# Performance work log

Measured on AMD Instinct MI355X. Metric: run time of the kernel, lower is better.

Reference implementation:

```python
"""Hybrid decoder layer with parallel head groups (Hymba-style integration).

Inputs:
  x            (BATCH, SEQ, D_MODEL) float32 residual stream
  attn_norm    (DEPTH, D_MODEL)            RMSNorm gain before the mixer
  w_in         (DEPTH, D_MODEL, 3*MIX_WIDTH) single combined q/k/v projection for all head groups
  lambda_q1/k1/q2/k2 (DEPTH, HEAD_DIM)     differential-attention lambda re-parameterisation
  diff_subln   (DEPTH, 2*HEAD_DIM)         headwise RMSNorm gain of differential heads
  sb_subln     (DEPTH, HEAD_DIM)           headwise RMSNorm gain of stick-breaking heads
  w_out        (DEPTH, MIX_WIDTH, D_MODEL) single output projection over concatenated heads
  mlp_norm     (DEPTH, D_MODEL)            RMSNorm gain before the MLP
  w_up         (DEPTH, D_MODEL, D_FF)      squared-ReLU MLP up projection
  w_down       (DEPTH, D_FF, D_MODEL)      MLP down projection
  final_norm   (D_MODEL,)                  final RMSNorm gain
Output: (BATCH, SEQ, D_MODEL)
"""
import math
import jax, jax.numpy as jnp
from jax import lax
import numpy as np

D_MODEL = 1024
BATCH = 16
SEQ = 2048
DEPTH = 1

HEAD_DIM = 64
DIFF_WIDTH = D_MODEL // 2
N_DIFF_HEADS = DIFF_WIDTH // (2 * HEAD_DIM)
SB_WIDTH = D_MODEL - DIFF_WIDTH
N_SB_HEADS = SB_WIDTH // HEAD_DIM
MIX_WIDTH = DIFF_WIDTH + SB_WIDTH
D_FF = 4 * D_MODEL
Q_BLOCK = 128
EPS = 1e-6
LAMBDA_STD = 0.1


def rmsnorm(x, gain):
    xf = x.astype(jnp.float32)
    inv = lax.rsqrt(jnp.mean(xf * xf, axis=-1, keepdims=True) + EPS)
    return (xf * inv * gain.astype(jnp.float32)).astype(x.dtype)


def lambda_init_fn(layer_idx):
    return 0.8 - 0.6 * math.exp(-0.3 * layer_idx)


def alibi_slopes(n_heads):
    return jnp.asarray([2.0 ** (-8.0 * (h + 1) / n_heads) for h in range(n_heads)], dtype=jnp.float32)


def diff_attn_block(q1, q2, k1, k2, v, lam, slopes, q0):
    tq, tk = q1.shape[2], k1.shape[2]
    qpos = q0 + jnp.arange(tq)
    kpos = jnp.arange(tk)
    dist = (qpos[:, None] - kpos[None, :]).astype(jnp.float32)
    causal = dist >= 0
    bias = -slopes[:, None, None] * dist
    scale = 1.0 / math.sqrt(HEAD_DIM)

    def probs(q, k):
        s = jnp.einsum('bhqd,bhkd->bhqk', q, k).astype(jnp.float32) * scale + bias
        s = jnp.where(causal, s, -jnp.inf)
        return jax.nn.softmax(s, axis=-1)

    a = probs(q1, k1) - lam * probs(q2, k2)
    return jnp.einsum('bhqk,bhkd->bhqd', a.astype(v.dtype), v)


def stick_breaking_block(q, k, v, q0):
    tq, tk = q.shape[2], k.shape[2]
    qpos = q0 + jnp.arange(tq)
    kpos = jnp.arange(tk)
    strict = kpos[None, :] < qpos[:, None]
    z = jnp.einsum('bhqd,bhkd->bhqk', q, k).astype(jnp.float32) * (1.0 / math.sqrt(HEAD_DIM))
    log_beta = jax.nn.log_sigmoid(z)
    log_om = jnp.where(strict, jax.nn.log_sigmoid(-z), 0.0)
    later = lax.cumsum(log_om, axis=3, reverse=True) - log_om
    w = jnp.where(strict, jnp.exp(log_beta + later), 0.0)
    return jnp.einsum('bhqk,bhkd->bhqd', w.astype(v.dtype), v)


def to_heads(t, n_heads, dim):
    b, s, _ = t.shape
    return t.reshape(b, s, n_heads, dim).transpose(0, 2, 1, 3)


def hybrid_mixer(h, w_in, lq1, lk1, lq2, lk2, diff_g, sb_g, w_out, layer_idx):
    b, s, _ = h.shape
    proj = jnp.einsum('bsd,de->bse', h, w_in)
    dq, dk, dv, sq, sk, sv = jnp.split(
        proj, np.cumsum([DIFF_WIDTH, DIFF_WIDTH, DIFF_WIDTH, SB_WIDTH, SB_WIDTH])[:].tolist(), axis=-1)
    dq = to_heads(dq, 2 * N_DIFF_HEADS, HEAD_DIM)
    dk = to_heads(dk, 2 * N_DIFF_HEADS, HEAD_DIM)
    q1, q2 = dq[:, 0::2], dq[:, 1::2]
    k1, k2 = dk[:, 0::2], dk[:, 1::2]
    dv = to_heads(dv, N_DIFF_HEADS, 2 * HEAD_DIM)
    sq = to_heads(sq, N_SB_HEADS, HEAD_DIM)
    sk = to_heads(sk, N_SB_HEADS, HEAD_DIM)
    sv = to_heads(sv, N_SB_HEADS, HEAD_DIM)

    lam_init = lambda_init_fn(layer_idx)
    lam = (jnp.exp(jnp.sum(lq1.astype(jnp.float32) * lk1.astype(jnp.float32)))
           - jnp.exp(jnp.sum(lq2.astype(jnp.float32) * lk2.astype(jnp.float32)))
           + lam_init)
    slopes = alibi_slopes(N_DIFF_HEADS)

    diff_out, sb_out = [], []
    for i in range(s // Q_BLOCK):
        q0 = i * Q_BLOCK
        qe = q0 + Q_BLOCK
        diff_out.append(diff_attn_block(q1[:, :, q0:qe], q2[:, :, q0:qe], k1[:, :, :qe], k2[:, :, :qe],
                                        dv[:, :, :qe], lam, slopes, q0))
        sb_out.append(stick_breaking_block(sq[:, :, q0:qe], sk[:, :, :qe], sv[:, :, :qe], q0))
    diff_o = jnp.concatenate(diff_out, axis=2)
    sb_o = jnp.concatenate(sb_out, axis=2)

    diff_o = rmsnorm(diff_o, diff_g) * (1.0 - lam_init)
    sb_o = rmsnorm(sb_o, sb_g)
    diff_o = diff_o.transpose(0, 2, 1, 3).reshape(b, s, DIFF_WIDTH)
    sb_o = sb_o.transpose(0, 2, 1, 3).reshape(b, s, SB_WIDTH)
    mixed = jnp.concatenate([diff_o, sb_o], axis=-1)
    return jnp.einsum('bse,ed->bsd', mixed, w_out)


def setup_inputs(seed: int = 0) -> dict:
    key = jax.random.key(seed)
    ks = jax.random.split(key, 14)
    f32 = jnp.float32
    n = jax.random.normal
    return {
        "x": n(ks[0], (BATCH, SEQ, D_MODEL), f32),
        "attn_norm": 1.0 + 0.02 * n(ks[1], (DEPTH, D_MODEL), f32),
        "w_in": n(ks[2], (DEPTH, D_MODEL, 3 * MIX_WIDTH), f32) * D_MODEL ** -0.5,
        "lambda_q1": LAMBDA_STD * n(ks[3], (DEPTH, HEAD_DIM), f32),
        "lambda_k1": LAMBDA_STD * n(ks[4], (DEPTH, HEAD_DIM), f32),
        "lambda_q2": LAMBDA_STD * n(ks[5], (DEPTH, HEAD_DIM), f32),
        "lambda_k2": LAMBDA_STD * n(ks[6], (DEPTH, HEAD_DIM), f32),
        "diff_subln": 1.0 + 0.02 * n(ks[7], (DEPTH, 2 * HEAD_DIM), f32),
        "sb_subln": 1.0 + 0.02 * n(ks[8], (DEPTH, HEAD_DIM), f32),
        "w_out": n(ks[9], (DEPTH, MIX_WIDTH, D_MODEL), f32) * MIX_WIDTH ** -0.5,
        "mlp_norm": 1.0 + 0.02 * n(ks[10], (DEPTH, D_MODEL), f32),
        "w_up": n(ks[11], (DEPTH, D_MODEL, D_FF), f32) * D_MODEL ** -0.5,
        "w_down": n(ks[12], (DEPTH, D_FF, D_MODEL), f32) * D_FF ** -0.5,
        "final_norm": 1.0 + 0.02 * n(ks[13], (D_MODEL,), f32),
    }


def reference(x, attn_norm, w_in, lambda_q1, lambda_k1, lambda_q2, lambda_k2, diff_subln, sb_subln,
              w_out, mlp_norm, w_up, w_down, final_norm):
    h = x
    for l in range(DEPTH):
        a = rmsnorm(h, attn_norm[l])
        h = h + hybrid_mixer(a, w_in[l], lambda_q1[l], lambda_k1[l], lambda_q2[l], lambda_k2[l],
                             diff_subln[l], sb_subln[l], w_out[l], l)
        m = rmsnorm(h, mlp_norm[l])
        u = jnp.square(jax.nn.relu(jnp.einsum('bsd,df->bsf', m, w_up[l])))
        h = h + jnp.einsum('bsf,fd->bsd', u, w_down[l])
    return rmsnorm(h, final_norm)
```

## Files before the change

kernel.hip:

```cpp
#include <hip/hip_runtime.h>
#include <hip/hip_cooperative_groups.h>
#include <cstdio>
#include <cstdint>
namespace cg = cooperative_groups;
namespace pg8 {
#define PG8_LAS __attribute__((address_space(3)))
typedef unsigned short bf16_t;
typedef short bf16x8 __attribute__((ext_vector_type(8)));
typedef float f32x4 __attribute__((ext_vector_type(4)));
typedef unsigned u32x4 __attribute__((ext_vector_type(4)));
constexpr int BM = 256, BK = 64, HALF = 128, HTB = HALF * BK * 2  , STAGE_BYTES = 8 * HTB, NXCD = 8, WGM = 8;

__host__ __device__ __forceinline__ int lds_byte(int r, int c) { const int st = (r >> 4) * 2 + (c >> 5), rr = r & 15, cc = c & 31, ob = rr * 64 + cc * 2; return st * 1024 + (ob ^ (((ob >> 9) & 1) << 5)); }
__host__ __device__ __forceinline__ void stage_rc(int b, int& R, int& C) { const int st = b / 1024, sb = b % 1024, swz = sb ^ (((sb >> 9) & 1) << 5); R = (st >> 1) * 16 + swz / 64; C = (st & 1) * 32 + (swz % 64) / 2; }
__host__ __device__ __forceinline__ int perm32(int rho) { const int n = rho >> 4, i = rho & 15; return 8 * (i >> 2) + 4 * n + (i & 3); }

struct Unit { int pm, pn; };
struct Gemm { const bf16_t* A; const bf16_t* Bt; int M, N, K; };

struct StaticOrder {
    int nM, nN, nwg, G, c;
    __host__ __device__ void init(int M, int N, int G_, int c_) { nM = M / BM; nN = N / BM; nwg = nM * nN; G = G_; c = c_; }
    __host__ __device__ bool next(int i, Unit& u) const {
        const long L = (long)i * G + c; if (L >= nwg) return false;
        int wgid = (int)L; { const int q = nwg / NXCD, r = nwg % NXCD, xcd = wgid % NXCD, off = wgid / NXCD; wgid = (xcd < r ? xcd * (q + 1) : r * (q + 1) + (xcd - r) * q) + off; }
        const int nig = WGM * nN, gid = wgid / nig, fm = gid * WGM, gsz = (nM - fm) < WGM ? (nM - fm) : WGM;
        u.pm = fm + ((wgid % nig) % gsz); u.pn = (wgid % nig) / gsz; return true;
    }
    __device__ __forceinline__ void a_ready(const Unit&) const {}
    __device__ __forceinline__ void done(const Unit&) const {}
};

__device__ __forceinline__ unsigned cvt_pk_bf16(float lo, float hi) { unsigned r; asm volatile("v_cvt_pk_bf16_f32 %0, %1, %2" : "=v"(r) : "v"(lo), "v"(hi)); return r; }
typedef unsigned u32x2 __attribute__((ext_vector_type(2)));
struct EpiBf16Plain {
    static constexpr bool PERM = true, AFTER_DRAIN = false;
    bf16_t* O; int ldc;
    __device__ __forceinline__ void operator()(const f32x4 (&acc)[2][2][4][2], const Unit& u, int wr, int wc, int fr, int fq) const {
        const int row0 = u.pm * BM + wr * 64 + fr; const int col0 = u.pn * BM + wc * 32 + 8 * fq;
#pragma unroll
        for (int ai = 0; ai < 2; ++ai)
#pragma unroll
            for (int m = 0; m < 4; ++m) { bf16_t* rowp = O + (size_t)(row0 + ai * HALF + m * 16) * ldc + col0;
#pragma unroll
                for (int bj = 0; bj < 2; ++bj) { const f32x4 v0 = acc[ai][bj][m][0], v1 = acc[ai][bj][m][1];
                    u32x4 w; w.x = cvt_pk_bf16(v0[0], v0[1]); w.y = cvt_pk_bf16(v0[2], v0[3]); w.z = cvt_pk_bf16(v1[0], v1[1]); w.w = cvt_pk_bf16(v1[2], v1[3]);
                    *(u32x4*)(rowp + bj * HALF) = w; } }
    }
};
struct EpiSqRelu {
    static constexpr bool PERM = true, AFTER_DRAIN = false;
    bf16_t* O; int ldc; const float* ss;
    __device__ __forceinline__ void operator()(const f32x4 (&acc)[2][2][4][2], const Unit& u, int wr, int wc, int fr, int fq) const {
        const int row0 = u.pm * BM + wr * 64 + fr; const int col0 = u.pn * BM + wc * 32 + 8 * fq;
#pragma unroll
        for (int ai = 0; ai < 2; ++ai)
#pragma unroll
            for (int m = 0; m < 4; ++m) { const int row = row0 + ai * HALF + m * 16; bf16_t* rowp = O + (size_t)row * ldc + col0;
                const float sv = __hip_atomic_load(ss + row, __ATOMIC_RELAXED, __HIP_MEMORY_SCOPE_AGENT);
                const float inv = rsqrtf(sv * (1.0f / 1024.0f) + 1e-6f), inv2 = inv * inv;
#pragma unroll
                for (int bj = 0; bj < 2; ++bj) { f32x4 v0 = acc[ai][bj][m][0], v1 = acc[ai][bj][m][1];
#pragma unroll
                    for (int e = 0; e < 4; ++e) { const float a = fmaxf(v0[e], 0.f), b = fmaxf(v1[e], 0.f); v0[e] = a * a * inv2; v1[e] = b * b * inv2; }
                    u32x4 w; w.x = cvt_pk_bf16(v0[0], v0[1]); w.y = cvt_pk_bf16(v0[2], v0[3]); w.z = cvt_pk_bf16(v1[0], v1[1]); w.w = cvt_pk_bf16(v1[2], v1[3]);
                    *(u32x4*)(rowp + bj * HALF) = w; } }
    }
};
struct EpiResid {
    static constexpr bool PERM = false, AFTER_DRAIN = false;
    const float* base; float* out; bf16_t* ob; float* ss; int ldc;
    __device__ __forceinline__ void operator()(const f32x4 (&acc)[2][2][4][2], const Unit& u, int wr, int wc, int fr, int fq) const {
        const int col0 = u.pn * BM + wc * 32 + 4 * fq;
#pragma unroll
        for (int ai = 0; ai < 2; ++ai)
#pragma unroll
            for (int m = 0; m < 4; ++m) { const int r = u.pm * BM + ai * HALF + wr * 64 + m * 16 + fr; const size_t off = (size_t)r * ldc + col0; float s = 0.f;
#pragma unroll
                for (int bj = 0; bj < 2; ++bj)
#pragma unroll
                    for (int n = 0; n < 2; ++n) { const f32x4 bs = *(const f32x4*)(base + off + bj * HALF + n * 16); const f32x4 o = bs + acc[ai][bj][m][n];
                        *(f32x4*)(out + off + bj * HALF + n * 16) = o; s += (o[0] * o[0] + o[1] * o[1]) + (o[2] * o[2] + o[3] * o[3]);
                        if (ob) { u32x2 w; w.x = cvt_pk_bf16(o[0], o[1]); w.y = cvt_pk_bf16(o[2], o[3]); *(u32x2*)(ob + off + bj * HALF + n * 16) = w; } }
                s += __shfl_xor(s, 16); s += __shfl_xor(s, 32);
                if (fq == 0) (void)__hip_atomic_fetch_add(ss + r, s, __ATOMIC_RELAXED, __HIP_MEMORY_SCOPE_AGENT); }
    }
};

template <class Epi, class Sched, bool ALIGN_EPI = false, bool SP2 = false>
__device__ __forceinline__ void gemm_phase(PG8_LAS unsigned char* lds, const Gemm g, const Sched& S, const Epi& E) {
    const int tid = threadIdx.x, wid = __builtin_amdgcn_readfirstlane(tid >> 6), lane = tid & 63, wr = wid >> 2, wc = wid & 3, fr = lane & 15, fq = lane >> 4;
    const int K = g.K, nt = K / BK;
    unsigned voffA[2], voffB[2];
#pragma unroll
    for (int i = 0; i < 2; ++i) { int R, C; stage_rc(tid * 16 + i * 8192, R, C); const int Rb = Epi::PERM ? ((R & ~31) + perm32(R & 31)) : R;
        voffA[i] = (unsigned)(R * K + C) * 2u; voffB[i] = (unsigned)(Rb * K + C) * 2u; }
    const size_t kstep = (size_t)(BK * 2);
    const size_t hstep = (size_t)HALF * K * 2;
    const size_t tstep = 2 * hstep;
    const unsigned ldsw = (unsigned)wid * 1024u;
    const int aoff = lds_byte(wr * 64 + fr, fq * 8), boff = lds_byte(wc * 32 + fr, fq * 8);
#define PG8_SA(b, h) (((b) * 2 + (h)) * HTB)
#define PG8_SB(b, h) ((4 + (b) * 2 + (h)) * HTB)
#define PG8_STAGE(bufoff, gbase, voff) do { _Pragma("unroll") for (int _i = 0; _i < 2; ++_i) \
        __builtin_amdgcn_global_load_lds((const unsigned*)((const char*)(gbase) + (voff)[_i]), (PG8_LAS unsigned*)(lds + (bufoff) + ldsw + _i * 8192), 16, 0, 0); } while (0)
#define PG8_LDA(dst, b, h) do { _Pragma("unroll") for (int m = 0; m < 4; ++m) _Pragma("unroll") for (int k = 0; k < 2; ++k) dst[m][k] = *(const PG8_LAS bf16x8*)(lds + PG8_SA(b, h) + aoff + m * 2048 + k * 1024); } while (0)
#define PG8_LDB(dst, b, h) do { _Pragma("unroll") for (int n = 0; n < 2; ++n) _Pragma("unroll") for (int k = 0; k < 2; ++k) dst[n][k] = *(const PG8_LAS bf16x8*)(lds + PG8_SB(b, h) + boff + n * 2048 + k * 1024); } while (0)
#define PG8_MMA(ai, bj, At, Bt) do { __builtin_amdgcn_s_setprio(1); _Pragma("unroll") for (int m = 0; m < 4; ++m) _Pragma("unroll") for (int n = 0; n < 2; ++n) _Pragma("unroll") for (int k = 0; k < 2; ++k) \
        acc[ai][bj][m][n] = __builtin_amdgcn_mfma_f32_16x16x32_bf16(Bt[n][k], At[m][k], acc[ai][bj][m][n], 0, 0, 0); __builtin_amdgcn_s_setprio(0); } while (0)
#define PG8_WAIT_V(n) asm volatile("s_waitcnt vmcnt(" #n ")" ::: "memory")
#define PG8_WAIT_L(n) asm volatile("s_waitcnt lgkmcnt(" #n ")" ::: "memory")
#define PG8_BAR __builtin_amdgcn_s_barrier()
#define PG8_SCHED __builtin_amdgcn_sched_barrier(0)
    Unit cur, nxt; int ui = 0;
    if (!S.next(0, cur)) return;
    f32x4 acc[2][2][4][2];
#pragma unroll
    for (int a = 0; a < 2; ++a)
#pragma unroll
        for (int b = 0; b < 2; ++b)
#pragma unroll
            for (int m = 0; m < 4; ++m)
#pragma unroll
                for (int n = 0; n < 2; ++n) acc[a][b][m][n] = (f32x4){0.f, 0.f, 0.f, 0.f};
    bf16x8 At[4][2], B0[2][2], B1[2][2];
    const char* cA = (const char*)g.A + (size_t)cur.pm * tstep; const char* cB = (const char*)g.Bt + (size_t)cur.pn * tstep;
    S.a_ready(cur);
    if constexpr (SP2) {
        PG8_STAGE(PG8_SB(0, 0), cB, voffB); PG8_STAGE(PG8_SB(0, 1), cB + hstep, voffB); PG8_STAGE(PG8_SA(0, 0), cA, voffA); PG8_STAGE(PG8_SA(0, 1), cA + hstep, voffA);
        if (wr == 1) PG8_BAR;
        PG8_WAIT_V(2); PG8_BAR;
        PG8_STAGE(PG8_SB(1, 0), cB + kstep, voffB); PG8_STAGE(PG8_SA(1, 0), cA + kstep, voffA); PG8_STAGE(PG8_SB(1, 1), cB + hstep + kstep, voffB);
        PG8_WAIT_V(6); PG8_BAR;
    } else {
        PG8_STAGE(PG8_SB(0, 0), cB, voffB); PG8_STAGE(PG8_SA(0, 0), cA, voffA); PG8_STAGE(PG8_SB(0, 1), cB + hstep, voffB); PG8_STAGE(PG8_SA(0, 1), cA + hstep, voffA);
        if (wr == 1) PG8_BAR;
        PG8_WAIT_V(4); PG8_BAR;
        PG8_STAGE(PG8_SB(1, 0), cB + kstep, voffB); PG8_STAGE(PG8_SA(1, 0), cA + kstep, voffA); PG8_STAGE(PG8_SB(1, 1), cB + hstep + kstep, voffB);
        PG8_WAIT_V(6); PG8_BAR;
    }
    for (;;) {
        const bool has_next = S.next(ui + 1, nxt);
        const char* nA = has_next ? (const char*)g.A + (size_t)nxt.pm * tstep : cA; const char* nB = has_next ? (const char*)g.Bt + (size_t)nxt.pn * tstep : cB;
        for (int t = 0; t < nt; t += 2) {
            const bool last = (t == nt - 2);
            const char* a1 = cA + (size_t)(t + 1) * kstep;
            const char* a2 = last ? nA : cA + (size_t)(t + 2) * kstep; const char* b2 = last ? nB : cB + (size_t)(t + 2) * kstep;
            const char* a3 = a2 + kstep; const char* b3 = b2 + kstep;
            if (last && has_next) S.a_ready(nxt);
            if constexpr (SP2) {
            PG8_LDB(B0, 0, 0); PG8_LDB(B1, 0, 1); PG8_SCHED; PG8_LDA(At, 0, 0); PG8_STAGE(PG8_SA(1, 1), a1 + hstep, voffA);
            PG8_WAIT_V(8); PG8_WAIT_L(0); PG8_BAR; PG8_MMA(0, 0, At, B0); PG8_MMA(0, 1, At, B1); PG8_BAR; PG8_SCHED;
            PG8_LDA(At, 0, 1); PG8_STAGE(PG8_SB(0, 0), b2, voffB); PG8_STAGE(PG8_SB(0, 1), b2 + hstep, voffB); PG8_STAGE(PG8_SA(0, 0), a2, voffA);
            PG8_WAIT_V(8); PG8_WAIT_L(0); PG8_BAR; PG8_MMA(1, 0, At, B0); PG8_MMA(1, 1, At, B1); PG8_BAR; PG8_SCHED;
            PG8_LDB(B0, 1, 0); PG8_LDB(B1, 1, 1); PG8_SCHED; PG8_LDA(At, 1, 0); PG8_STAGE(PG8_SA(0, 1), a2 + hstep, voffA);
            PG8_WAIT_V(8); PG8_WAIT_L(0); PG8_BAR; PG8_MMA(0, 0, At, B0); PG8_MMA(0, 1, At, B1); PG8_BAR; PG8_SCHED;
            PG8_LDA(At, 1, 1); PG8_STAGE(PG8_SB(1, 0), b3, voffB); PG8_STAGE(PG8_SB(1, 1), b3 + hstep, voffB); PG8_STAGE(PG8_SA(1, 0), a3, voffA);
            PG8_WAIT_V(8); PG8_WAIT_L(0); PG8_BAR; PG8_MMA(1, 0, At, B0); PG8_MMA(1, 1, At, B1); PG8_BAR; PG8_SCHED;
            } else {
            PG8_LDB(B0, 0, 0); PG8_SCHED; PG8_LDA(At, 0, 0); PG8_STAGE(PG8_SA(1, 1), a1 + hstep, voffA);
            PG8_WAIT_L(8); PG8_BAR; PG8_WAIT_L(0); PG8_MMA(0, 0, At, B0); PG8_BAR; PG8_SCHED;
            PG8_LDB(B1, 0, 1); PG8_STAGE(PG8_SB(0, 0), b2, voffB);
            PG8_BAR; PG8_WAIT_L(0); PG8_MMA(0, 1, At, B1); PG8_BAR;
            PG8_LDA(At, 0, 1); PG8_STAGE(PG8_SA(0, 0), a2, voffA);
            PG8_BAR; PG8_WAIT_L(0); PG8_MMA(1, 0, At, B0); PG8_BAR; PG8_SCHED;
            PG8_STAGE(PG8_SB(0, 1), b2 + hstep, voffB);
            PG8_WAIT_V(6); PG8_BAR; PG8_MMA(1, 1, At, B1); PG8_BAR;
            PG8_LDB(B0, 1, 0); PG8_SCHED; PG8_LDA(At, 1, 0); PG8_STAGE(PG8_SA(0, 1), a2 + hstep, voffA);
            PG8_WAIT_L(8); PG8_BAR; PG8_WAIT_L(0); PG8_MMA(0, 0, At, B0); PG8_BAR; PG8_SCHED;
            PG8_LDB(B1, 1, 1); PG8_STAGE(PG8_SB(1, 0), b3, voffB);
            PG8_BAR; PG8_WAIT_L(0); PG8_MMA(0, 1, At, B1); PG8_BAR;
            PG8_LDA(At, 1, 1); PG8_STAGE(PG8_SA(1, 0), a3, voffA);
            PG8_BAR; PG8_WAIT_L(0); PG8_MMA(1, 0, At, B0); PG8_BAR; PG8_SCHED;
            PG8_STAGE(PG8_SB(1, 1), b3 + hstep, voffB);
            PG8_WAIT_V(6); PG8_BAR; PG8_MMA(1, 1, At, B1); PG8_BAR;
            }
        }
        if constexpr (ALIGN_EPI) { if (wr == 0) PG8_BAR; }
        if constexpr (!Epi::AFTER_DRAIN) { E(acc, cur, wr, wc, fr, fq); S.done(cur); }
        if (!has_next) break;
#pragma unroll
        for (int a = 0; a < 2; ++a)
#pragma unroll
            for (int b = 0; b < 2; ++b)
#pragma unroll
                for (int m = 0; m < 4; ++m)
#pragma unroll
                    for (int n = 0; n < 2; ++n) acc[a][b][m][n] = (f32x4){0.f, 0.f, 0.f, 0.f};
        cur = nxt; cA = nA; cB = nB; ++ui;
        if constexpr (ALIGN_EPI) { if (wr == 1) PG8_BAR; }
    }
    PG8_WAIT_V(0);
    if constexpr (!ALIGN_EPI) { if (wr == 0) PG8_BAR; }
    PG8_BAR;
    if constexpr (Epi::AFTER_DRAIN) { E.fused(acc, cur, wr, wc, fr, fq, lds, wid, lane); S.done(cur); }
#undef PG8_SA
#undef PG8_SB
#undef PG8_STAGE
#undef PG8_LDA
#undef PG8_LDB
#undef PG8_MMA
#undef PG8_WAIT_V
#undef PG8_WAIT_L
#undef PG8_BAR
#undef PG8_SCHED
}
}
#ifndef PG8_SP2
#define PG8_SP2 true
#endif
#ifndef PG8_ALIGN
#define PG8_ALIGN true
#endif
constexpr int NWAVES = 8;
constexpr int BATCH = 16, SEQ = 2048, D = 1024, FF = 4096, NPROJ = 3072;
constexpr int M = BATCH * SEQ;
constexpr float EPS = 1e-6f;
constexpr int C_DQ = 0, C_DK = 512, C_DV = 1024, C_SQ = 1536, C_SK = 2048, C_SV = 2560;
constexpr size_t MiB = 1u << 20;
constexpr size_t WS_CTL = 0, CTL_ZERO_BYTES = 1 * MiB;
constexpr size_t WS_SS1 = 0, WS_SS2 = 256 * 1024;
constexpr size_t WS_WQKV = 2 * MiB, WS_WO = 8 * MiB, WS_W1 = 10 * MiB, WS_W2 = 18 * MiB;
constexpr size_t WS_XN = 32 * MiB;
constexpr size_t WS_PROJ = 96 * MiB;
constexpr size_t WS_MIX = 288 * MiB;
constexpr size_t WS_U = 96 * MiB;
constexpr size_t WS_END = 352 * MiB;
constexpr int RING_OFF = 0, RING_BYTES = 131072;
constexpr int LDS_BYTES = 147456;

#define GAS __attribute__((address_space(1)))
#define LAS __attribute__((address_space(3)))
typedef unsigned short bf16;
typedef unsigned v4u __attribute__((ext_vector_type(4)));
typedef float f32x4 __attribute__((ext_vector_type(4)));
#define LDS_WAIT() asm volatile("s_waitcnt lgkmcnt(0)" ::: "memory")
__device__ __forceinline__ unsigned f2bf(float f) { unsigned u = __builtin_bit_cast(unsigned, f); return (u + 0x7fffu + ((u >> 16) & 1u)) >> 16; }
__device__ __forceinline__ unsigned pk2(float lo, float hi) { return f2bf(lo) | (f2bf(hi) << 16); }
__device__ __forceinline__ float bflo(unsigned w) { return __builtin_bit_cast(float, w << 16); }
__device__ __forceinline__ float bfhi(unsigned w) { return __builtin_bit_cast(float, w & 0xffff0000u); }

struct Frame {
    LAS unsigned char* lds;
    int tid, lane, wave, vcu, G;
};
__device__ __forceinline__ float wave_sum(float v) {
#pragma unroll
    for (int o = 1; o < 64; o <<= 1) v += __shfl_xor(v, o);
    return v;
}
__device__ __forceinline__ void p0_transpose_item(const float* W, int K, int N, bf16* WT, const float* ks, LAS float* scr, int item, int lane) {
    const int nblk = N / 32, kb = item / nblk, nb = item % nblk, k0 = 64 * kb, n0 = 32 * nb;
#pragma unroll 8
    for (int i = 0; i < 32; ++i) { const int kk = 2 * i + (lane >> 5); float v = W[(size_t)(k0 + kk) * N + n0 + (lane & 31)]; if (ks) v *= ks[k0 + kk]; scr[kk * 33 + (lane & 31)] = v; }
    LDS_WAIT(); asm volatile("" ::: "memory");
    const int c = lane & 7;
#pragma unroll
    for (int j = 0; j < 4; ++j) { const int n = (lane >> 3) + 8 * j; const LAS float* s = scr + (8 * c) * 33 + n;
        v4u o; o.x = pk2(s[0 * 33], s[1 * 33]); o.y = pk2(s[2 * 33], s[3 * 33]); o.z = pk2(s[4 * 33], s[5 * 33]); o.w = pk2(s[6 * 33], s[7 * 33]);
        *(GAS v4u*)(WT + (size_t)(n0 + n) * K + k0 + 8 * c) = o; }
    LDS_WAIT(); asm volatile("" ::: "memory");
}
__device__ __forceinline__ void rms_row_to_bf16(int lane, const float* xrow, const float* g, bf16* orow) {
    const GAS f32x4* xr = (const GAS f32x4*)xrow + lane; const GAS f32x4* gr = (const GAS f32x4*)g + lane;
    f32x4 v[4]; float s = 0.f;
#pragma unroll
    for (int j = 0; j < 4; ++j) { v[j] = xr[64 * j]; s += (v[j].x * v[j].x + v[j].y * v[j].y) + (v[j].z * v[j].z + v[j].w * v[j].w); }
    const float inv = rsqrtf(wave_sum(s) * (1.f / D) + EPS);
    GAS unsigned long long* o8 = (GAS unsigned long long*)orow + lane;
#pragma unroll
    for (int j = 0; j < 4; ++j) { const f32x4 gg = gr[64 * j];
        o8[64 * j] = (unsigned long long)pk2(v[j].x * inv * gg.x, v[j].y * inv * gg.y) | ((unsigned long long)pk2(v[j].z * inv * gg.z, v[j].w * inv * gg.w) << 32); }
}
struct Args { const float* in[14]; float* out; unsigned char* ws; int ph_lo, ph_hi, coop, pad; };

__device__ __forceinline__ void p0_prologue(Frame& F, const Args& a) {
    LAS float* scr = (LAS float*)(F.lds + RING_OFF + F.wave * 16384);
    const int gw = F.vcu * NWAVES + F.wave, NGW = F.G * NWAVES;
    unsigned char* ws = a.ws;
    constexpr int I_IN = (D / 64) * (NPROJ / 32), I_O = (D / 64) * (D / 32), I_1 = (D / 64) * (FF / 32), I_2 = (FF / 64) * (D / 32);
    constexpr int NITEMS = I_IN + I_O + I_1 + I_2;
    for (int it = gw; it < NITEMS; it += NGW) {
        int r = it;
        if (r < I_IN) { p0_transpose_item(a.in[2], D, NPROJ, (bf16*)(ws + WS_WQKV), nullptr, scr, r, F.lane); continue; } r -= I_IN;
        if (r < I_O) { p0_transpose_item(a.in[9], D, D, (bf16*)(ws + WS_WO), nullptr, scr, r, F.lane); continue; } r -= I_O;
        if (r < I_1) { p0_transpose_item(a.in[11], D, FF, (bf16*)(ws + WS_W1), a.in[10], scr, r, F.lane); continue; } r -= I_1;
        p0_transpose_item(a.in[12], FF, D, (bf16*)(ws + WS_W2), nullptr, scr, r, F.lane);
    }
    for (int m = gw; m < M; m += NGW) rms_row_to_bf16(F.lane, a.in[0] + (size_t)m * D, a.in[1], (bf16*)(ws + WS_XN) + (size_t)m * D);
}
__device__ __forceinline__ void p6_final(Frame& F, const Args& a) {
    const int gw = F.vcu * NWAVES + F.wave, NGW = F.G * NWAVES;
    const float* ss2 = (const float*)(a.ws + WS_SS2); const GAS f32x4* gr = (const GAS f32x4*)a.in[13] + F.lane;
    f32x4 gg[4];
#pragma unroll
    for (int j = 0; j < 4; ++j) gg[j] = gr[64 * j];
    for (int m = gw; m < M; m += NGW) {
        const float inv = rsqrtf(__hip_atomic_load(ss2 + m, __ATOMIC_RELAXED, __HIP_MEMORY_SCOPE_AGENT) * (1.f / D) + EPS);
        GAS f32x4* o = (GAS f32x4*)(a.out + (size_t)m * D) + F.lane;
#pragma unroll
        for (int j = 0; j < 4; ++j) { f32x4 v = o[64 * j]; v = v * inv * gg[j]; o[64 * j] = v; }
    }
}
typedef unsigned u32x4g __attribute__((ext_vector_type(4)));
__device__ __forceinline__ float lam_of(const float* lq1, const float* lk1, const float* lq2, const float* lk2) {
    float s1 = 0.f, s2 = 0.f;
    for (int i = 0; i < 64; ++i) { s1 += lq1[i] * lk1[i]; s2 += lq2[i] * lk2[i]; }
    return __expf(s1) - __expf(s2) + 0.2f;
}
namespace mixer {
typedef short bf16x8 __attribute__((ext_vector_type(8)));
typedef short s16x4 __attribute__((ext_vector_type(4)));
typedef short v4i16_t __attribute__((ext_vector_type(4)));
typedef float f32x16 __attribute__((ext_vector_type(16)));
typedef unsigned u32x4 __attribute__((ext_vector_type(4)));
typedef unsigned u32x2 __attribute__((ext_vector_type(2)));
typedef float f32x2_t __attribute__((ext_vector_type(2))); typedef __bf16 bf16x2_t __attribute__((ext_vector_type(2)));
constexpr int KSTR = 144, KBUF = 64 * KSTR;
constexpr int VSTRD = 320, VBUFD = 64 * VSTRD;
constexpr int VSTRS = 192, VBUFS = 64 * VSTRS;
constexpr int OFF_K = 0, OFF_V = 2 * KBUF, OFF_CNT = OFF_V + 2 * VBUFD, OFF_O1 = OFF_CNT + 128;
static_assert(OFF_O1 + 65536 <= RING_BYTES, "mixer LDS map");
constexpr float LOG2E = 1.4426950408889634f, LN2 = 0.6931471805599453f;
__device__ __forceinline__ s16x4 vtr(const LAS unsigned char* p) { return __builtin_bit_cast(s16x4, __builtin_amdgcn_ds_read_tr16_b64_v4i16((LAS v4i16_t*)p)); }
__device__ __forceinline__ unsigned cvtpk(float lo, float hi) { f32x2_t v = {lo, hi}; bf16x2_t b = __builtin_convertvector(v, bf16x2_t); return __builtin_bit_cast(unsigned, b); }
__device__ __forceinline__ float xhalf(float v) { return __shfl_xor(v, 32); }
#define CROW(r) (((r) & 3) + 8 * ((r) >> 2))
__device__ __forceinline__ void qk_tile(f32x16& p0, f32x16& p1, const LAS unsigned char* Kt, const bf16x8 (&qr)[4], int r32, int hi) {
    const LAS unsigned char* kb = Kt + r32 * KSTR + hi * 16;
#pragma unroll
    for (int r = 0; r < 16; ++r) { p0[r] = 0.f; p1[r] = 0.f; }
#pragma unroll
    for (int d0 = 0; d0 < 4; ++d0) {
        const bf16x8 a0 = *(const LAS bf16x8*)(kb + d0 * 32), a1 = *(const LAS bf16x8*)(kb + 32 * KSTR + d0 * 32);
        p0 = __builtin_amdgcn_mfma_f32_32x32x16_bf16(a0, qr[d0], p0, 0, 0, 0); p1 = __builtin_amdgcn_mfma_f32_32x32x16_bf16(a1, qr[d0], p1, 0, 0, 0); }
}
template <int NB, int VSTR> __device__ __forceinline__ void pv_tile(f32x16 (&o)[NB], const LAS unsigned char* vb, const f32x16& p0, const f32x16& p1) {
    u32x4 pw[4];
#pragma unroll
    for (int e = 0; e < 4; ++e) { pw[0][e] = cvtpk(p0[2 * e], p0[2 * e + 1]); pw[1][e] = cvtpk(p0[8 + 2 * e], p0[9 + 2 * e]); pw[2][e] = cvtpk(p1[2 * e], p1[2 * e + 1]); pw[3][e] = cvtpk(p1[8 + 2 * e], p1[9 + 2 * e]); }
#pragma unroll
    for (int ks = 0; ks < 4; ++ks)
#pragma unroll
        for (int nb = 0; nb < NB; ++nb) {
            const s16x4 lo = vtr(vb + (ks * 16) * VSTR + nb * 64), hh = vtr(vb + (ks * 16 + 8) * VSTR + nb * 64);
            const bf16x8 vf = {lo[0], lo[1], lo[2], lo[3], hh[0], hh[1], hh[2], hh[3]};
            o[nb] = __builtin_amdgcn_mfma_f32_32x32x16_bf16(vf, __builtin_bit_cast(bf16x8, pw[ks]), o[nb], 0, 0, 0); }
}
__device__ __forceinline__ void diff_unit(LAS unsigned char* lds, const bf16* proj, bf16* mixo, int b, int h, int qb, float lam, const float* g) {
    const int tid = threadIdx.x, lane = tid & 63, r32 = lane & 31, hi = lane >> 5, wid = __builtin_amdgcn_readfirstlane(tid >> 6);
    const size_t rowb = (size_t)b * SEQ; const int q0 = qb * 256, qw0 = q0 + wid * 32, qpos = qw0 + r32, NT = (q0 + 256) / 64;
    const float slope2 = exp2f(-2.f * (float)(h + 1)) * LOG2E, C2 = 0.125f * LOG2E;
    const int krow = tid >> 3, kch = tid & 7, vrow = tid >> 4, vch = tid & 15;
    const int vlane = (4 * (lane >> 5) + ((lane & 15) >> 2)) * VSTRD + (16 * ((lane >> 4) & 1) + 4 * (lane & 3)) * 2;
    LAS unsigned* o1s = (LAS unsigned*)(lds + OFF_O1) + wid * 2048 + lane;
    f32x16 o[4];
    for (int map = 0; map < 2; ++map) {
        const bf16* Qp = proj + (rowb + qpos) * NPROJ + C_DQ + h * 128 + map * 64;
        const bf16* Kb = proj + rowb * NPROJ + C_DK + h * 128 + map * 64 + (size_t)krow * NPROJ + kch * 8;
        const bf16* Vb = proj + rowb * NPROJ + C_DV + h * 128 + (size_t)vrow * NPROJ + vch * 8;
        bf16x8 qr[4];
#pragma unroll
        for (int d0 = 0; d0 < 4; ++d0) qr[d0] = *(const bf16x8*)(Qp + 16 * d0 + 8 * hi);
#pragma unroll
        for (int nb = 0; nb < 4; ++nb)
#pragma unroll
            for (int r = 0; r < 16; ++r) o[nb][r] = 0.f;
        float mref = -1e30f, l = 0.f;
        u32x4 kreg = *(const u32x4*)(Kb), vreg0 = *(const u32x4*)(Vb), vreg1 = *(const u32x4*)(Vb + (size_t)32 * NPROJ);
        __syncthreads();
        *(LAS u32x4*)(lds + OFF_K + krow * KSTR + kch * 16) = kreg; *(LAS u32x4*)(lds + OFF_V + vrow * VSTRD + vch * 16) = vreg0; *(LAS u32x4*)(lds + OFF_V + (vrow + 32) * VSTRD + vch * 16) = vreg1;
        __syncthreads();
        for (int t = 0; t < NT; ++t) {
            const int buf = t & 1;
            if (t + 1 < NT) { const size_t go = (size_t)(64 * (t + 1)) * NPROJ; kreg = *(const u32x4*)(Kb + go); vreg0 = *(const u32x4*)(Vb + go); vreg1 = *(const u32x4*)(Vb + go + (size_t)32 * NPROJ); }
            if (64 * t <= qw0) {
                f32x16 p0, p1;
                qk_tile(p0, p1, lds + OFF_K + buf * KBUF, qr, r32, hi);
                const int di = qpos - 64 * t - 4 * hi; const float bb = -slope2 * (float)di;
                const bool diag = (64 * t + 63 > qw0);
                float rm = -INFINITY;
#pragma unroll
                for (int r = 0; r < 16; ++r) {
                    p0[r] = __builtin_fmaf(p0[r], C2, __builtin_fmaf(slope2, (float)CROW(r), bb)); p1[r] = __builtin_fmaf(p1[r], C2, __builtin_fmaf(slope2, (float)(CROW(r) + 32), bb));
                    if (diag) { if (CROW(r) > di) p0[r] = -INFINITY; if (CROW(r) + 32 > di) p1[r] = -INFINITY; }
                    rm = fmaxf(rm, fmaxf(p0[r], p1[r])); }
                rm = fmaxf(rm, xhalf(rm));
                if (__any(rm > mref + 8.f)) {
                    const float mn = fmaxf(mref, rm), al = __builtin_amdgcn_exp2f(mref - mn); mref = mn; l *= al;
#pragma unroll
                    for (int nb = 0; nb < 4; ++nb)
#pragma unroll
                        for (int r = 0; r < 16; ++r) o[nb][r] *= al; }
                float ps = 0.f;
#pragma unroll
                for (int r = 0; r < 16; ++r) { p0[r] = __builtin_amdgcn_exp2f(p0[r] - mref); p1[r] = __builtin_amdgcn_exp2f(p1[r] - mref); ps += p0[r] + p1[r]; }
                l += ps;
                pv_tile<4, VSTRD>(o, lds + OFF_V + buf * VBUFD + vlane, p0, p1);
            }
            if (t + 1 < NT) { const int nb_ = buf ^ 1; *(LAS u32x4*)(lds + OFF_K + nb_ * KBUF + krow * KSTR + kch * 16) = kreg;
                *(LAS u32x4*)(lds + OFF_V + nb_ * VBUFD + vrow * VSTRD + vch * 16) = vreg0; *(LAS u32x4*)(lds + OFF_V + nb_ * VBUFD + (vrow + 32) * VSTRD + vch * 16) = vreg1; }
            __syncthreads();
        }
        const float lt = l + xhalf(l);
        if (map == 0) { const float rl = 1.f / lt;
#pragma unroll
            for (int nb = 0; nb < 4; ++nb)
#pragma unroll
                for (int k = 0; k < 8; ++k) o1s[(nb * 8 + k) * 64] = cvtpk(o[nb][2 * k] * rl, o[nb][2 * k + 1] * rl);
        } else { const float rl2 = lam / lt; float ssq = 0.f;
#pragma unroll
            for (int nb = 0; nb < 4; ++nb)
#pragma unroll
                for (int k = 0; k < 8; ++k) { const unsigned ow = o1s[(nb * 8 + k) * 64]; const float a = bflo(ow) - o[nb][2 * k] * rl2, c = bfhi(ow) - o[nb][2 * k + 1] * rl2; o[nb][2 * k] = a; o[nb][2 * k + 1] = c; ssq += a * a + c * c; }
            ssq += xhalf(ssq);
            const float inv = rsqrtf(ssq * (1.f / 128.f) + EPS) * 0.8f;
            bf16* orow = mixo + (rowb + qpos) * D + h * 128 + 4 * hi;
#pragma unroll
            for (int nb = 0; nb < 4; ++nb)
#pragma unroll
                for (int gq = 0; gq < 4; ++gq) { const int d = 32 * nb + 8 * gq; const f32x4 gv = *(const f32x4*)(g + d + 4 * hi);
                    u32x2 w; w.x = cvtpk(o[nb][4 * gq] * inv * gv[0], o[nb][4 * gq + 1] * inv * gv[1]); w.y = cvtpk(o[nb][4 * gq + 2] * inv * gv[2], o[nb][4 * gq + 3] * inv * gv[3]);
                    *(u32x2*)(orow + d) = w; }
        }
    }
}
__device__ __forceinline__ void sb_unit(LAS unsigned char* lds, const bf16* proj, bf16* mixo, int b, int h, int qb, const float* g) {
    const int tid = threadIdx.x, lane = tid & 63, r32 = lane & 31, hi = lane >> 5, wid = __builtin_amdgcn_readfirstlane(tid >> 6);
    const size_t rowb = (size_t)b * SEQ; const int q0 = qb * 256, qw0 = q0 + wid * 32, qpos = qw0 + r32, NT = (q0 + 256) / 64;
    const int krow = tid >> 3, kch = tid & 7;
    const int vlane = (4 * (lane >> 5) + ((lane & 15) >> 2)) * VSTRS + (16 * ((lane >> 4) & 1) + 4 * (lane & 3)) * 2;
    LAS int* cnt = (LAS int*)(lds + OFF_CNT);
    const bf16* Qp = proj + (rowb + qpos) * NPROJ + C_SQ + h * 64;
    const bf16* Kb = proj + rowb * NPROJ + C_SK + h * 64 + (size_t)krow * NPROJ + kch * 8;
    const bf16* Vb = proj + rowb * NPROJ + C_SV + h * 64 + (size_t)krow * NPROJ + kch * 8;
    bf16x8 qr[4];
#pragma unroll
    for (int d0 = 0; d0 < 4; ++d0) qr[d0] = *(const bf16x8*)(Qp + 16 * d0 + 8 * hi);
    f32x16 o[2];
#pragma unroll
    for (int nb = 0; nb < 2; ++nb)
#pragma unroll
        for (int r = 0; r < 16; ++r) o[nb][r] = 0.f;
    float R = 0.f; bool done = false;
    { const size_t go = (size_t)(64 * (NT - 1)) * NPROJ; u32x4 kreg = *(const u32x4*)(Kb + go), vreg = *(const u32x4*)(Vb + go);
      __syncthreads();
      if (tid < 32) cnt[tid] = 0;
      *(LAS u32x4*)(lds + OFF_K + krow * KSTR + kch * 16) = kreg; *(LAS u32x4*)(lds + OFF_V + krow * VSTRS + kch * 16) = vreg;
      __syncthreads(); }
    for (int it = 0; it < NT; ++it) {
        const int t = NT - 1 - it, buf = it & 1;
        u32x4 kreg, vreg;
        if (it + 1 < NT) { const size_t go = (size_t)(64 * (t - 1)) * NPROJ; kreg = *(const u32x4*)(Kb + go); vreg = *(const u32x4*)(Vb + go); }
        if (64 * t <= qw0 && !done) {
            f32x16 p0, p1, m0, m1;
            qk_tile(p0, p1, lds + OFF_K + buf * KBUF, qr, r32, hi);
            const int di = qpos - 64 * t - 4 * hi;
#pragma unroll
            for (int r = 0; r < 16; ++r) {
                const float z0 = p0[r] * 0.125f, z1 = p1[r] * 0.125f;
                const float e0 = __builtin_amdgcn_exp2f(-fabsf(z0) * LOG2E), e1 = __builtin_amdgcn_exp2f(-fabsf(z1) * LOG2E);
                const float ls0 = fminf(z0, 0.f) - __builtin_amdgcn_logf(1.f + e0) * LN2, ls1 = fminf(z1, 0.f) - __builtin_amdgcn_logf(1.f + e1) * LN2;
                const bool v0 = CROW(r) < di, v1 = CROW(r) + 32 < di;
                p0[r] = v0 ? ls0 : -INFINITY; p1[r] = v1 ? ls1 : -INFINITY;
                m0[r] = v0 ? ls0 - z0 : 0.f; m1[r] = v1 ? ls1 - z1 : 0.f; }
            float b0[4], b1[4], c0[4], c1[4];
#pragma unroll
            for (int gq = 0; gq < 4; ++gq) { const float s0 = (m0[4 * gq] + m0[4 * gq + 1]) + (m0[4 * gq + 2] + m0[4 * gq + 3]), s1 = (m1[4 * gq] + m1[4 * gq + 1]) + (m1[4 * gq + 2] + m1[4 * gq + 3]);
                b0[gq] = xhalf(s0); b1[gq] = xhalf(s1); c0[gq] = s0 + b0[gq]; c1[gq] = s1 + b1[gq]; }
            const float tot1 = (c1[0] + c1[1]) + (c1[2] + c1[3]), tot0 = (c0[0] + c0[1]) + (c0[2] + c0[3]);
            float S0[4], S1[4];
            S1[3] = R; S1[2] = S1[3] + c1[3]; S1[1] = S1[2] + c1[2]; S1[0] = S1[1] + c1[1];
            S0[3] = R + tot1; S0[2] = S0[3] + c0[3]; S0[1] = S0[2] + c0[2]; S0[0] = S0[1] + c0[1];
#pragma unroll
            for (int gq = 0; gq < 4; ++gq) {
                float l0 = S0[gq] + (hi == 0 ? b0[gq] : 0.f), l1 = S1[gq] + (hi == 0 ? b1[gq] : 0.f);
#pragma unroll
                for (int e = 3; e >= 0; --e) { const int r = 4 * gq + e;
                    const float w0 = __builtin_amdgcn_exp2f((p0[r] + l0) * LOG2E), w1 = __builtin_amdgcn_exp2f((p1[r] + l1) * LOG2E);
                    l0 += m0[r]; l1 += m1[r]; p0[r] = w0; p1[r] = w1; } }
            R += tot0 + tot1;
            pv_tile<2, VSTRS>(o, lds + OFF_V + buf * VBUFS + vlane, p0, p1);
            done = __all(R < -110.f);
        }
        if (done && lane == 0) (void)__hip_atomic_fetch_add(cnt + it, 1, __ATOMIC_RELAXED, __HIP_MEMORY_SCOPE_WORKGROUP);
        if (it + 1 < NT) { const int nb_ = buf ^ 1; *(LAS u32x4*)(lds + OFF_K + nb_ * KBUF + krow * KSTR + kch * 16) = kreg; *(LAS u32x4*)(lds + OFF_V + nb_ * VBUFS + krow * VSTRS + kch * 16) = vreg; }
        __syncthreads();
        if (__hip_atomic_load(cnt + it, __ATOMIC_RELAXED, __HIP_MEMORY_SCOPE_WORKGROUP) == 8) break;
    }
    float ssq = 0.f;
#pragma unroll
    for (int nb = 0; nb < 2; ++nb)
#pragma unroll
        for (int r = 0; r < 16; ++r) ssq += o[nb][r] * o[nb][r];
    ssq += xhalf(ssq);
    const float inv = rsqrtf(ssq * (1.f / 64.f) + EPS);
    bf16* orow = mixo + (rowb + qpos) * D + 512 + h * 64 + 4 * hi;
#pragma unroll
    for (int nb = 0; nb < 2; ++nb)
#pragma unroll
        for (int gq = 0; gq < 4; ++gq) { const int d = 32 * nb + 8 * gq; const f32x4 gv = *(const f32x4*)(g + d + 4 * hi);
            u32x2 w; w.x = cvtpk(o[nb][4 * gq] * inv * gv[0], o[nb][4 * gq + 1] * inv * gv[1]); w.y = cvtpk(o[nb][4 * gq + 2] * inv * gv[2], o[nb][4 * gq + 3] * inv * gv[3]);
            *(u32x2*)(orow + d) = w; }
}
#undef CROW
}
__global__ void __launch_bounds__(NWAVES * 64, 2) fwd(Args args) {
    extern __shared__ __attribute__((aligned(16))) unsigned char lds[];
    Frame F;
    F.lds = (LAS unsigned char*)lds;
    F.tid = threadIdx.x; F.lane = F.tid & 63; F.wave = __builtin_amdgcn_readfirstlane(F.tid >> 6);
    F.G = gridDim.x; { const int bx = blockIdx.x; F.vcu = (F.G % 8 == 0) ? (bx % 8) * (F.G / 8) + bx / 8 : bx; }
    unsigned char* ws = args.ws;
    const int lo = args.ph_lo, hi = args.ph_hi;
#define IN(k) (lo <= (k) && (k) < hi)
#define SEAM(k) do { if (IN(k) && IN((k) + 1)) { cg::this_grid().sync(); } } while (0)
    if (IN(0)) { p0_prologue(F, args); } SEAM(0);
    if (IN(1)) {
        pg8::Gemm g{(const bf16*)(ws + WS_XN), (const bf16*)(ws + WS_WQKV), M, NPROJ, D}; pg8::StaticOrder S; S.init(M, NPROJ, F.G, (int)blockIdx.x);
        pg8::EpiBf16Plain E{(bf16*)(ws + WS_PROJ), NPROJ};
        pg8::gemm_phase<pg8::EpiBf16Plain, pg8::StaticOrder, PG8_ALIGN, PG8_SP2>(F.lds + RING_OFF, g, S, E);
    } SEAM(1);
    if (IN(2)) {
        const float lam = lam_of(args.in[3], args.in[4], args.in[5], args.in[6]);
        const bf16* proj = (const bf16*)(ws + WS_PROJ); bf16* mixo = (bf16*)(ws + WS_MIX);
        for (int pr = F.vcu; pr < BATCH * 4 * 4; pr += F.G) { const int bh = pr >> 2, s = pr & 3;
            for (int k = 0; k < 2; ++k) mixer::diff_unit(F.lds, proj, mixo, bh >> 2, bh & 3, k ? s : 7 - s, lam, args.in[7]); }
        for (int u = F.vcu; u < BATCH * 8 * 8; u += F.G) { const int bh = u >> 3, qb = (u + (u >> 8) * 3) & 7;
            mixer::sb_unit(F.lds, proj, mixo, bh >> 3, bh & 7, qb, args.in[8]); }
    }
    SEAM(2);
    if (IN(3)) {
        pg8::Gemm g{(const bf16*)(ws + WS_MIX), (const bf16*)(ws + WS_WO), M, D, D}; pg8::StaticOrder S; S.init(M, D, F.G, (int)blockIdx.x);
        pg8::EpiResid E{args.in[0], args.out, (bf16*)(ws + WS_XN), (float*)(ws + WS_SS1), D};
        pg8::gemm_phase<pg8::EpiResid, pg8::StaticOrder, PG8_ALIGN, PG8_SP2>(F.lds + RING_OFF, g, S, E);
    } SEAM(3);
    if (IN(4)) {
        pg8::Gemm g{(const bf16*)(ws + WS_XN), (const bf16*)(ws + WS_W1), M, FF, D}; pg8::StaticOrder S; S.init(M, FF, F.G, (int)blockIdx.x);
        pg8::EpiSqRelu E{(bf16*)(ws + WS_U), FF, (const float*)(ws + WS_SS1)};
        pg8::gemm_phase<pg8::EpiSqRelu, pg8::StaticOrder, PG8_ALIGN, PG8_SP2>(F.lds + RING_OFF, g, S, E);
    } SEAM(4);
    if (IN(5)) {
        pg8::Gemm g{(const bf16*)(ws + WS_U), (const bf16*)(ws + WS_W2), M, D, FF}; pg8::StaticOrder S; S.init(M, D, F.G, (int)blockIdx.x);
        pg8::EpiResid E{args.out, args.out, nullptr, (float*)(ws + WS_SS2), D};
        pg8::gemm_phase<pg8::EpiResid, pg8::StaticOrder, PG8_ALIGN, PG8_SP2>(F.lds + RING_OFF, g, S, E);
    } SEAM(5);
    if (IN(6)) { p6_final(F, args); }
#undef IN
#undef SEAM
}

extern "C" void kernel_launch(void* const* d_in, const int* in_sizes, int n_in, void* d_out, int out_size, void* d_ws, size_t ws_size, hipStream_t stream) {
    static int grid = 0;
    if (grid == 0) {
        if (n_in != 14 || in_sizes[0] != M * D || out_size != M * D || ws_size < WS_END) { fprintf(stderr, "kernel_launch: unexpected shapes (n_in %d, in0 %d, out %d, ws %zu)\n", n_in, n_in > 0 ? in_sizes[0] : -1, out_size, ws_size); grid = -1; return; }
        int dev = 0, cus = 0;
        if (hipGetDevice(&dev) != hipSuccess || hipDeviceGetAttribute(&cus, hipDeviceAttributeMultiprocessorCount, dev) != hipSuccess) { grid = -1; return; }
        if (hipFuncSetAttribute((const void*)fwd, hipFuncAttributeMaxDynamicSharedMemorySize, LDS_BYTES) != hipSuccess) { fprintf(stderr, "kernel_launch: hipFuncSetAttribute failed\n"); grid = -1; return; }
        grid = cus;
    }
    if (grid < 0) return;
    (void)hipMemsetAsync((char*)d_ws + WS_CTL, 0, CTL_ZERO_BYTES, stream);
    Args a{};
    for (int i = 0; i < 14; ++i) a.in[i] = (const float*)d_in[i];
    a.out = (float*)d_out; a.ws = (unsigned char*)d_ws; a.coop = 0; a.pad = 0;
    unsigned char* ws = (unsigned char*)d_ws;
    a.ph_lo = 0; a.ph_hi = 7; a.coop = 1;
    void* kargs[] = {&a};
    hipError_t e = hipLaunchCooperativeKernel((const void*)fwd, dim3(grid), dim3(NWAVES * 64), kargs, LDS_BYTES, stream);
    if (e != hipSuccess) fprintf(stderr, "kernel_launch: cooperative launch failed: %s (grid %d)\n", hipGetErrorString(e), grid);
}
```

Before: 1.335 ms.

## Replace cooperative grid sync with hierarchical per-XCD atomic barrier and add phase repeat probes

```diff
diff --git a/kernel.hip b/kernel.hip
--- a/kernel.hip
+++ b/kernel.hip
@@ -289,7 +289,7 @@
     }
     for (int m = gw; m < M; m += NGW) rms_row_to_bf16(F.lane, a.in[0] + (size_t)m * D, a.in[1], (bf16*)(ws + WS_XN) + (size_t)m * D);
 }
-__device__ __forceinline__ void p6_final(Frame& F, const Args& a) {
+__device__ __forceinline__ void p6_final(Frame& F, const Args& a, float* dst) {
     const int gw = F.vcu * NWAVES + F.wave, NGW = F.G * NWAVES;
     const float* ss2 = (const float*)(a.ws + WS_SS2); const GAS f32x4* gr = (const GAS f32x4*)a.in[13] + F.lane;
     f32x4 gg[4];
@@ -297,9 +297,9 @@
     for (int j = 0; j < 4; ++j) gg[j] = gr[64 * j];
     for (int m = gw; m < M; m += NGW) {
         const float inv = rsqrtf(__hip_atomic_load(ss2 + m, __ATOMIC_RELAXED, __HIP_MEMORY_SCOPE_AGENT) * (1.f / D) + EPS);
-        GAS f32x4* o = (GAS f32x4*)(a.out + (size_t)m * D) + F.lane;
-#pragma unroll
-        for (int j = 0; j < 4; ++j) { f32x4 v = o[64 * j]; v = v * inv * gg[j]; o[64 * j] = v; }
+        const GAS f32x4* o = (const GAS f32x4*)(a.out + (size_t)m * D) + F.lane; GAS f32x4* w = (GAS f32x4*)(dst + (size_t)m * D) + F.lane;
+#pragma unroll
+        for (int j = 0; j < 4; ++j) { f32x4 v = o[64 * j]; v = v * inv * gg[j]; w[64 * j] = v; }
     }
 }
 typedef unsigned u32x4g __attribute__((ext_vector_type(4)));
@@ -505,6 +505,101 @@
 }
 #undef CROW
 }
+#ifndef REP0
+#define REP0 1
+#endif
+#ifndef REP1
+#define REP1 1
+#endif
+#ifndef REP2D
+#define REP2D 1
+#endif
+#ifndef REP2S
+#define REP2S 1
+#endif
+#ifndef REP3
+#define REP3 1
+#endif
+#ifndef REP5
+#define REP5 1
+#endif
+#ifndef REP6
+#define REP6 1
+#endif
+#ifndef REP4
+#define REP4 1
+#endif
+typedef GAS unsigned gu32;
+constexpr size_t WS_BAR = 768 * 1024;
+constexpr int MISC_OFF = RING_BYTES + 320;
+#define XB_TMO      128
+#define XB_XCNT(j)  (256  + 64 * (j))
+#define XB_XSUB(j)  (1280 + 64 * (j))
+#define XB_XGEN(j)  (2304 + 64 * (j))
+#define XB_TOP      3328
+#define XB_TOPGEN   3392
+#define XCD_BAR_WORDS 3456
+#define XB_SPIN_CAP (1u << 18)
+
+__device__ __forceinline__ unsigned xb_ld(unsigned* p)              { return __hip_atomic_load(p, __ATOMIC_RELAXED, __HIP_MEMORY_SCOPE_AGENT); }
+__device__ __forceinline__ unsigned xb_add(unsigned* p, unsigned v) { return __hip_atomic_fetch_add(p, v, __ATOMIC_RELAXED, __HIP_MEMORY_SCOPE_AGENT); }
+__device__ __forceinline__ unsigned xb_xcc_id() { return (unsigned)__builtin_amdgcn_s_getreg((3 << 11) | 20) & 0xFu; }
+#define XB_SPIN(cond, bar) do { unsigned _sp = 0; while (cond) { __builtin_amdgcn_s_sleep(1); \
+    if ((++_sp & 255u) == 0u) { if (xb_ld(&(bar)[XB_TMO])) break; if (_sp > XB_SPIN_CAP) { atomicAdd(&(bar)[XB_TMO], 1u); break; } } } } while (0)
+
+struct XcdBarrier {
+    unsigned* bar; unsigned x;
+    volatile LAS unsigned* st;
+};
+
+__device__ __forceinline__ XcdBarrier xcd_barrier_post(unsigned* bar, volatile LAS unsigned* st) {
+    XcdBarrier b; b.bar = bar; b.x = xb_xcc_id(); b.st = st;
+    if (threadIdx.x == 0) (void)xb_add(&bar[XB_XCNT(b.x)], 1u);
+    return b;
+}
+__device__ __forceinline__ void xcd_barrier_complete(unsigned* bar, unsigned x, unsigned& nloc, unsigned& nx) {
+    const unsigned G = gridDim.x * gridDim.y * gridDim.z;
+    unsigned sum, cnt, mine, sp = 0u;
+    for (;;) {
+        sum = 0u; cnt = 0u; mine = 0u;
+#pragma unroll
+        for (unsigned j = 0; j < 16; ++j) { const unsigned c = xb_ld(&bar[XB_XCNT(j)]); sum += c; cnt += (c > 0u) ? 1u : 0u; mine = (j == x) ? c : mine; }
+        if (sum == G) break;
+        __builtin_amdgcn_s_sleep(1);
+        if ((++sp & 255u) == 0u) { if (xb_ld(&bar[XB_TMO])) break; if (sp > XB_SPIN_CAP) { atomicAdd(&bar[XB_TMO], 1u); break; } }
+    }
+    nloc = mine > 0u ? mine : 1u; nx = cnt > 0u ? cnt : 1u;
+}
+
+__device__ __forceinline__ void xcd_barrier(const XcdBarrier& b) {
+    asm volatile("s_waitcnt vmcnt(0)" ::: "memory");
+    __syncthreads();
+    if (threadIdx.x == 0) {
+        unsigned* bar = b.bar;
+        __builtin_amdgcn_s_waitcnt(0);
+        unsigned nloc = b.st[0], nx = b.st[1];
+        if (nloc == 0u) { xcd_barrier_complete(bar, b.x, nloc, nx); b.st[0] = nloc; b.st[1] = nx; }
+        const unsigned old = xb_add(&bar[XB_XSUB(b.x)], 1u);
+        const unsigned gen = old / nloc;
+        if (old + 1u == (gen + 1u) * nloc) {
+            __builtin_amdgcn_fence(__ATOMIC_RELEASE, "agent");
+            asm volatile("s_waitcnt vmcnt(0)" ::: "memory");
+            const unsigned og = xb_add(&bar[XB_TOP], 1u);
+            const unsigned tg = og / nx;
+            if (og + 1u == (tg + 1u) * nx) xb_add(&bar[XB_TOPGEN], 1u);
+            else XB_SPIN(xb_ld(&bar[XB_TOPGEN]) == tg, bar);
+            __builtin_amdgcn_fence(__ATOMIC_ACQUIRE, "agent");
+            xb_add(&bar[XB_XGEN(b.x)], 1u);
+            asm volatile("s_waitcnt vmcnt(0)" ::: "memory");
+        } else {
+            XB_SPIN(xb_ld(&bar[XB_XGEN(b.x)]) == gen, bar);
+            __builtin_amdgcn_fence(__ATOMIC_ACQUIRE, "agent");
+            asm volatile("s_waitcnt vmcnt(0)" ::: "memory");
+        }
+    }
+    __syncthreads();
+}
+
 __global__ void __launch_bounds__(NWAVES * 64, 2) fwd(Args args) {
     extern __shared__ __attribute__((aligned(16))) unsigned char lds[];
     Frame F;
@@ -513,10 +608,14 @@
     F.G = gridDim.x; { const int bx = blockIdx.x; F.vcu = (F.G % 8 == 0) ? (bx % 8) * (F.G / 8) + bx / 8 : bx; }
     unsigned char* ws = args.ws;
     const int lo = args.ph_lo, hi = args.ph_hi;
+    for (int u = F.tid; u < (LDS_BYTES - RING_BYTES) / 4; u += NWAVES * 64) ((LAS unsigned*)(F.lds + RING_BYTES))[u] = 0u;
+    __syncthreads();
+    if (args.coop == 2) cg::this_grid().sync();
+    XcdBarrier bar = xcd_barrier_post((unsigned*)(ws + WS_BAR), (volatile LAS unsigned*)(F.lds + MISC_OFF) + 8);
 #define IN(k) (lo <= (k) && (k) < hi)
-#define SEAM(k) do { if (IN(k) && IN((k) + 1)) { cg::this_grid().sync(); } } while (0)
-    if (IN(0)) { p0_prologue(F, args); } SEAM(0);
-    if (IN(1)) {
+#define SEAM(k) do { if (IN(k) && IN((k) + 1)) { xcd_barrier(bar); } } while (0)
+    if (IN(0)) { for (int rep = 0; rep < REP0; ++rep) p0_prologue(F, args); } SEAM(0);
+    if (IN(1)) for (int rep = 0; rep < REP1; ++rep) {
         pg8::Gemm g{(const bf16*)(ws + WS_XN), (const bf16*)(ws + WS_WQKV), M, NPROJ, D}; pg8::StaticOrder S; S.init(M, NPROJ, F.G, (int)blockIdx.x);
         pg8::EpiBf16Plain E{(bf16*)(ws + WS_PROJ), NPROJ};
         pg8::gemm_phase<pg8::EpiBf16Plain, pg8::StaticOrder, PG8_ALIGN, PG8_SP2>(F.lds + RING_OFF, g, S, E);
@@ -524,28 +623,39 @@
     if (IN(2)) {
         const float lam = lam_of(args.in[3], args.in[4], args.in[5], args.in[6]);
         const bf16* proj = (const bf16*)(ws + WS_PROJ); bf16* mixo = (bf16*)(ws + WS_MIX);
-        for (int pr = F.vcu; pr < BATCH * 4 * 4; pr += F.G) { const int bh = pr >> 2, s = pr & 3;
+        for (int pr_ = F.vcu; pr_ < BATCH * 4 * 4 * REP2D; pr_ += F.G) { const int pr = pr_ & (BATCH * 4 * 4 - 1), bh = pr >> 2, s = pr & 3;
             for (int k = 0; k < 2; ++k) mixer::diff_unit(F.lds, proj, mixo, bh >> 2, bh & 3, k ? s : 7 - s, lam, args.in[7]); }
-        for (int u = F.vcu; u < BATCH * 8 * 8; u += F.G) { const int bh = u >> 3, qb = (u + (u >> 8) * 3) & 7;
+        for (int u_ = F.vcu; u_ < BATCH * 8 * 8 * REP2S; u_ += F.G) { const int u = u_ & (BATCH * 8 * 8 - 1), bh = u >> 3, qb = (u + (u >> 8) * 3) & 7;
             mixer::sb_unit(F.lds, proj, mixo, bh >> 3, bh & 7, qb, args.in[8]); }
     }
     SEAM(2);
+    if (IN(3) && REP3 > 1) {
+        pg8::Gemm g{(const bf16*)(ws + WS_MIX), (const bf16*)(ws + WS_WO), M, D, D}; pg8::StaticOrder S; S.init(M, D, F.G, (int)blockIdx.x);
+        pg8::EpiResid E{args.in[0], (float*)(ws + WS_PROJ), (bf16*)(ws + WS_PROJ + 128 * MiB), (float*)(ws + 512 * 1024), D};
+        pg8::gemm_phase<pg8::EpiResid, pg8::StaticOrder, PG8_ALIGN, PG8_SP2>(F.lds + RING_OFF, g, S, E);
+    }
     if (IN(3)) {
         pg8::Gemm g{(const bf16*)(ws + WS_MIX), (const bf16*)(ws + WS_WO), M, D, D}; pg8::StaticOrder S; S.init(M, D, F.G, (int)blockIdx.x);
         pg8::EpiResid E{args.in[0], args.out, (bf16*)(ws + WS_XN), (float*)(ws + WS_SS1), D};
         pg8::gemm_phase<pg8::EpiResid, pg8::StaticOrder, PG8_ALIGN, PG8_SP2>(F.lds + RING_OFF, g, S, E);
     } SEAM(3);
-    if (IN(4)) {
+    if (IN(4)) for (int rep = 0; rep < REP4; ++rep) {
         pg8::Gemm g{(const bf16*)(ws + WS_XN), (const bf16*)(ws + WS_W1), M, FF, D}; pg8::StaticOrder S; S.init(M, FF, F.G, (int)blockIdx.x);
         pg8::EpiSqRelu E{(bf16*)(ws + WS_U), FF, (const float*)(ws + WS_SS1)};
         pg8::gemm_phase<pg8::EpiSqRelu, pg8::StaticOrder, PG8_ALIGN, PG8_SP2>(F.lds + RING_OFF, g, S, E);
     } SEAM(4);
+    if (IN(5) && REP5 > 1) {
+        pg8::Gemm g{(const bf16*)(ws + WS_U), (const bf16*)(ws + WS_W2), M, D, FF}; pg8::StaticOrder S; S.init(M, D, F.G, (int)blockIdx.x);
+        pg8::EpiResid E{args.out, (float*)(ws + 352 * MiB), nullptr, (float*)(ws + 512 * 1024), D};
+        pg8::gemm_phase<pg8::EpiResid, pg8::StaticOrder, PG8_ALIGN, PG8_SP2>(F.lds + RING_OFF, g, S, E);
+    }
     if (IN(5)) {
         pg8::Gemm g{(const bf16*)(ws + WS_U), (const bf16*)(ws + WS_W2), M, D, FF}; pg8::StaticOrder S; S.init(M, D, F.G, (int)blockIdx.x);
         pg8::EpiResid E{args.out, args.out, nullptr, (float*)(ws + WS_SS2), D};
         pg8::gemm_phase<pg8::EpiResid, pg8::StaticOrder, PG8_ALIGN, PG8_SP2>(F.lds + RING_OFF, g, S, E);
     } SEAM(5);
-    if (IN(6)) { p6_final(F, args); }
+    if (IN(6) && REP6 > 1) { p6_final(F, args, (float*)(ws + 352 * MiB)); }
+    if (IN(6)) { p6_final(F, args, args.out); }
 #undef IN
 #undef SEAM
 }
```

After: 1.193 ms. 1.12x faster.
